# Performance work log

Hardware: AMD Instinct MI355X
Metric: run time of the kernel (lower is better)

The kernel has to match this reference:

```python
"""Hybrid bidirectional encoder block (Hymba-style parallel head groups).

Each layer:
  n = RMSNorm(h)
  one combined input projection n @ w_in, columns partitioned into
    group A: 2-D neighbourhood attention (NATTEN style) q/k/v, 8 heads x 64
    group B: bidirectional gated linear attention (GLA, chunked) q/k (4 x 64),
             v and output gate r (4 x 128), two rank-16 decay-gate factors
             (one per scan direction)
  h = h + concat(A(n), B(n)) @ w_out
  h = h + squared-ReLU MLP(RMSNorm(h))
final RMSNorm.

Inputs: x (BATCH, SEQ, D_MODEL) float32 plus per-layer parameters stacked on a
leading DEPTH axis. Output: (BATCH, SEQ, D_MODEL).
Tokens form a grid: row = t // GRID_W, col = t % GRID_W.
"""
import jax, jax.numpy as jnp
from jax import lax
import numpy as np

D_MODEL = 1024
BATCH = 2
SEQ = 8192
DEPTH = 1

GRID_W = 64
NA_HEAD_DIM = 64
NA_WIDTH = D_MODEL // 2
NA_HEADS = NA_WIDTH // NA_HEAD_DIM
NA_KH = 8
NA_KW = 16
GLA_HEADS = 4
GLA_VAL_WIDTH = D_MODEL - NA_WIDTH
GLA_DV = GLA_VAL_WIDTH // GLA_HEADS
GLA_DK = GLA_DV // 2
GLA_KEY_WIDTH = GLA_HEADS * GLA_DK
GLA_GATE_RANK = 16
GLA_GATE_NORM = 16.0
GLA_CHUNK = 64
D_MIX = NA_WIDTH + GLA_VAL_WIDTH
D_FF = 4 * D_MODEL
IN_SPLITS = [NA_WIDTH, NA_WIDTH, NA_WIDTH,
             GLA_KEY_WIDTH, GLA_KEY_WIDTH, GLA_VAL_WIDTH, GLA_VAL_WIDTH,
             GLA_GATE_RANK, GLA_GATE_RANK]
D_IN = sum(IN_SPLITS)
EPS = 1e-6


def rmsnorm(x, g):
    xf = x.astype(jnp.float32)
    y = xf * lax.rsqrt(jnp.mean(xf * xf, axis=-1, keepdims=True) + EPS)
    return (y * g.astype(jnp.float32)).astype(x.dtype)


def neighbourhood_attention(q, k, v, rpb):
    """q,k,v: (B, T, H, dh); rpb: (H, 2*NA_KH-1, 2*NA_KW-1). Returns (B, T, H*dh)."""
    B, T, H, dh = q.shape
    R = T // GRID_W
    W = GRID_W
    KH = min(NA_KH, R)
    KW = NA_KW
    grid = lambda t: t.reshape(B, R, W, H, dh).transpose(0, 3, 1, 2, 4)
    qg, kg, vg = grid(q), grid(k), grid(v)
    rows = jnp.arange(R)
    row_start = jnp.clip(rows - KH // 2, 0, R - KH)
    row_idx = row_start[:, None] + jnp.arange(KH)[None, :]
    k_rows = kg[:, :, row_idx]
    v_rows = vg[:, :, row_idx]
    scores = jnp.einsum('bhrqd,bhrikd->bhrqik', qg, k_rows).astype(jnp.float32)
    scores = scores * (dh ** -0.5)
    dr_idx = row_idx - rows[:, None] + (NA_KH - 1)
    cols = jnp.arange(W)
    dc = cols[None, :] - cols[:, None]
    dc_idx = jnp.clip(dc, -(KW - 1), KW - 1) + (KW - 1)
    bias = rpb.astype(jnp.float32)[:, dr_idx[:, None, :, None], dc_idx[None, :, None, :]]
    col_start = jnp.clip(cols - KW // 2, 0, W - KW)
    in_win = (cols[None, :] >= col_start[:, None]) & (cols[None, :] < col_start[:, None] + KW)
    scores = jnp.where(in_win[None, None, None, :, None, :], scores + bias[None], -jnp.inf)
    p = jax.nn.softmax(scores.reshape(B, H, R, W, KH * W), axis=-1).reshape(B, H, R, W, KH, W)
    out = jnp.einsum('bhrqik,bhrikd->bhrqd', p.astype(v.dtype), v_rows)
    return out.transpose(0, 2, 3, 1, 4).reshape(B, T, H * dh)


def gla_chunked(q, k, v, log_a, strict):
    """One-direction chunked GLA. q,k,log_a: (B,H,T,dk); v: (B,H,T,dv).
    o_i = q_i^T S_i with S_i = sum_{j<=i (or j<i if strict)} (prod_{m=j+1..i} a_m) k_j v_j^T."""
    B, H, T, dk = q.shape
    dv = v.shape[-1]
    C = GLA_CHUNK
    N = T // C
    q = q.reshape(B, H, N, C, dk)
    k = k.reshape(B, H, N, C, dk)
    v = v.reshape(B, H, N, C, dv)
    b = jnp.cumsum(log_a.reshape(B, H, N, C, dk), axis=-2)
    q_dec = q * jnp.exp(b)
    k_inv = k * jnp.exp(-b)
    mask = jnp.tril(jnp.ones((C, C), dtype=bool), k=-1 if strict else 0)
    A = jnp.where(mask, jnp.einsum('bhnid,bhnjd->bhnij', q_dec, k_inv), 0.0)
    o_intra = jnp.einsum('bhnij,bhnje->bhnie', A, v)
    b_last = b[..., -1:, :]
    contrib = jnp.einsum('bhncd,bhnce->bhnde', k * jnp.exp(b_last - b), v)
    decay = jnp.exp(b_last[..., 0, :])

    def step(S, inp):
        g, c = inp
        return g[..., None] * S + c, S

    S0 = jnp.zeros((B, H, dk, dv), dtype=contrib.dtype)
    _, S_prev = lax.scan(step, S0, (jnp.moveaxis(decay, 2, 0), jnp.moveaxis(contrib, 2, 0)))
    S_prev = jnp.moveaxis(S_prev, 0, 2)
    o = o_intra + jnp.einsum('bhncd,bhnde->bhnce', q_dec, S_prev)
    return o.reshape(B, H, T, dv)


def bidirectional_gla(q, k, v, r, z_f, z_b, gu_f, gb_f, gu_b, gb_b, norm_g):
    """q,k: (B,T,Hk*dk); v,r: (B,T,H*dv); z_*: (B,T,rank). Returns (B,T,H*dv)."""
    B, T, _ = q.shape
    bhtd = lambda t, d: t.reshape(B, T, GLA_HEADS, d).transpose(0, 2, 1, 3)
    qh = bhtd(q, GLA_DK) * (GLA_DK ** -0.5)
    kh = bhtd(k, GLA_DK)
    vh = bhtd(v, GLA_DV)
    log_a_f = jax.nn.log_sigmoid((z_f @ gu_f + gb_f).astype(jnp.float32)) / GLA_GATE_NORM
    log_a_b = jax.nn.log_sigmoid((z_b @ gu_b + gb_b).astype(jnp.float32)) / GLA_GATE_NORM
    la_f = bhtd(log_a_f, GLA_DK)
    la_b = bhtd(log_a_b, GLA_DK)
    fwd = gla_chunked(qh, kh, vh, la_f, strict=False)
    flip = lambda t: jnp.flip(t, axis=2)
    bwd = flip(gla_chunked(flip(qh), flip(kh), flip(vh), flip(la_b), strict=True))
    o = (fwd + bwd).astype(v.dtype).transpose(0, 2, 1, 3)
    o = rmsnorm(o, norm_g) * jax.nn.silu(r.reshape(B, T, GLA_HEADS, GLA_DV))
    return o.reshape(B, T, GLA_VAL_WIDTH)


def hybrid_mixer(h, ln_g, w_in, rpb, gu_f, gb_f, gu_b, gb_b, norm_g, w_out):
    B, T, _ = h.shape
    n = rmsnorm(h, ln_g)
    proj = n @ w_in
    offsets = [int(o) for o in np.cumsum(IN_SPLITS)[:-1]]
    qa, ka, va, qg, kg, vg, rg, zf, zb = jnp.split(proj, offsets, axis=-1)
    na_heads = lambda t: t.reshape(B, T, NA_HEADS, NA_HEAD_DIM)
    y_na = neighbourhood_attention(na_heads(qa), na_heads(ka), na_heads(va), rpb)
    y_gla = bidirectional_gla(qg, kg, vg, rg, zf, zb, gu_f, gb_f, gu_b, gb_b, norm_g)
    return jnp.concatenate([y_na, y_gla], axis=-1) @ w_out


def sqrelu_mlp(h, ln_g, w1, w2):
    u = rmsnorm(h, ln_g) @ w1
    return jnp.square(jax.nn.relu(u)) @ w2


def setup_inputs(seed: int = 0) -> dict:
    key = jax.random.key(seed)
    ks = jax.random.split(key, 16)
    nrm = lambda k, shape, s: jax.random.normal(k, shape, jnp.float32) * s
    L = DEPTH
    return {
        "x": nrm(ks[0], (BATCH, SEQ, D_MODEL), 1.0),
        "ln_mix_g": 1.0 + nrm(ks[1], (L, D_MODEL), 0.02),
        "w_in": nrm(ks[2], (L, D_MODEL, D_IN), D_MODEL ** -0.5),
        "na_rpb": nrm(ks[3], (L, NA_HEADS, 2 * NA_KH - 1, 2 * NA_KW - 1), 0.02),
        "gla_gate_up_fwd": nrm(ks[4], (L, GLA_GATE_RANK, GLA_KEY_WIDTH), GLA_GATE_RANK ** -0.5),
        "gla_gate_bias_fwd": nrm(ks[5], (L, GLA_KEY_WIDTH), 0.1),
        "gla_gate_up_bwd": nrm(ks[6], (L, GLA_GATE_RANK, GLA_KEY_WIDTH), GLA_GATE_RANK ** -0.5),
        "gla_gate_bias_bwd": nrm(ks[7], (L, GLA_KEY_WIDTH), 0.1),
        "gla_norm_g": 1.0 + nrm(ks[8], (L, GLA_DV), 0.02),
        "w_out": nrm(ks[9], (L, D_MIX, D_MODEL), D_MIX ** -0.5),
        "ln_ff_g": 1.0 + nrm(ks[10], (L, D_MODEL), 0.02),
        "w_ff1": nrm(ks[11], (L, D_MODEL, D_FF), D_MODEL ** -0.5),
        "w_ff2": nrm(ks[12], (L, D_FF, D_MODEL), D_FF ** -0.5),
        "ln_final_g": 1.0 + nrm(ks[13], (D_MODEL,), 0.02),
    }


def reference(x, ln_mix_g, w_in, na_rpb, gla_gate_up_fwd, gla_gate_bias_fwd,
              gla_gate_up_bwd, gla_gate_bias_bwd, gla_norm_g, w_out,
              ln_ff_g, w_ff1, w_ff2, ln_final_g):
    h = x
    for l in range(DEPTH):
        h = h + hybrid_mixer(h, ln_mix_g[l], w_in[l], na_rpb[l],
                             gla_gate_up_fwd[l], gla_gate_bias_fwd[l],
                             gla_gate_up_bwd[l], gla_gate_bias_bwd[l],
                             gla_norm_g[l], w_out[l])
        h = h + sqrelu_mlp(h, ln_ff_g[l], w_ff1[l], w_ff2[l])
    return rmsnorm(h, ln_final_g)
```

## Files before the change

kernel.hip:

```cpp
#include <hip/hip_runtime.h>
#include <hip/hip_cooperative_groups.h>
#include <cstdio>
#include <cstdint>
#include <cmath>
namespace cg = cooperative_groups;
namespace pg8 {
#define PG8_LAS __attribute__((address_space(3)))
typedef unsigned short bf16_t;
typedef short bf16x8 __attribute__((ext_vector_type(8)));
typedef float f32x4 __attribute__((ext_vector_type(4)));
typedef unsigned u32x4 __attribute__((ext_vector_type(4)));
constexpr int BM = 256, BK = 64, HALF = 128, HTB = HALF * BK * 2  , STAGE_BYTES = 8 * HTB, NXCD = 8, WGM = 8;

__host__ __device__ __forceinline__ int lds_byte(int r, int c) { const int st = (r >> 4) * 2 + (c >> 5), rr = r & 15, cc = c & 31, ob = rr * 64 + cc * 2; return st * 1024 + (ob ^ (((ob >> 9) & 1) << 5)); }
__host__ __device__ __forceinline__ void stage_rc(int b, int& R, int& C) { const int st = b / 1024, sb = b % 1024, swz = sb ^ (((sb >> 9) & 1) << 5); R = (st >> 1) * 16 + swz / 64; C = (st & 1) * 32 + (swz % 64) / 2; }
__host__ __device__ __forceinline__ int perm32(int rho) { const int n = rho >> 4, i = rho & 15; return 8 * (i >> 2) + 4 * n + (i & 3); }

struct Unit { int pm, pn; };
struct Gemm { const bf16_t* A; const bf16_t* Bt; int M, N, K; };

struct StaticOrder {
    int nM, nN, nwg, G, c;
    __host__ __device__ void init(int M, int N, int G_, int c_) { nM = M / BM; nN = N / BM; nwg = nM * nN; G = G_; c = c_; }
    __host__ __device__ bool next(int i, Unit& u) const {
// ... 223 lines not shown
        for (int t = 0; t < nt; t += 2) {
            const bool last = (t == nt - 2);
            const char* a1 = cA + (size_t)(t + 1) * kstep;
            const char* a2 = last ? nA : cA + (size_t)(t + 2) * kstep; const char* b2 = last ? nB : cB + (size_t)(t + 2) * kstep;
            const char* a3 = a2 + kstep; const char* b3 = b2 + kstep;
            if (last && has_next) S.a_ready(nxt);
            if constexpr (SP2) {
            PG8_LDB(B0, 0, 0); PG8_LDB(B1, 0, 1); PG8_SCHED; PG8_LDA(At, 0, 0); PG8_STAGE(PG8_SA(1, 1), a1 + hstep, voffA);
            PG8_WAIT_V(8); PG8_WAIT_L(0); PG8_BAR; PG8_MMA(0, 0, At, B0); PG8_MMA(0, 1, At, B1); PG8_BAR; PG8_SCHED;
            PG8_LDA(At, 0, 1); PG8_STAGE(PG8_SB(0, 0), b2, voffB); PG8_STAGE(PG8_SB(0, 1), b2 + hstep, voffB); PG8_STAGE(PG8_SA(0, 0), a2, voffA);
            PG8_WAIT_V(8); PG8_WAIT_L(0); PG8_BAR; PG8_MMA(1, 0, At, B0); PG8_MMA(1, 1, At, B1); PG8_BAR; PG8_SCHED;
            PG8_LDB(B0, 1, 0); PG8_LDB(B1, 1, 1); PG8_SCHED; PG8_LDA(At, 1, 0); PG8_STAGE(PG8_SA(0, 1), a2 + hstep, voffA);
            PG8_WAIT_V(8); PG8_WAIT_L(0); PG8_BAR; PG8_MMA(0, 0, At, B0); PG8_MMA(0, 1, At, B1); PG8_BAR; PG8_SCHED;
            PG8_LDA(At, 1, 1); PG8_STAGE(PG8_SB(1, 0), b3, voffB); PG8_STAGE(PG8_SB(1, 1), b3 + hstep, voffB); PG8_STAGE(PG8_SA(1, 0), a3, voffA);
            PG8_WAIT_V(8); PG8_WAIT_L(0); PG8_BAR; PG8_MMA(1, 0, At, B0); PG8_MMA(1, 1, At, B1); PG8_BAR; PG8_SCHED;
            } else {
            PG8_LDB(B0, 0, 0); PG8_SCHED; PG8_LDA(At, 0, 0); PG8_STAGE(PG8_SA(1, 1), a1 + hstep, voffA);
            PG8_WAIT_L(8); PG8_BAR; PG8_WAIT_L(0); PG8_MMA(0, 0, At, B0); PG8_BAR; PG8_SCHED;
            PG8_LDB(B1, 0, 1); PG8_STAGE(PG8_SB(0, 0), b2, voffB);
            PG8_BAR; PG8_WAIT_L(0); PG8_MMA(0, 1, At, B1); PG8_BAR;
            PG8_LDA(At, 0, 1); PG8_STAGE(PG8_SA(0, 0), a2, voffA);
            PG8_BAR; PG8_WAIT_L(0); PG8_MMA(1, 0, At, B0); PG8_BAR; PG8_SCHED;
            PG8_STAGE(PG8_SB(0, 1), b2 + hstep, voffB);
            PG8_WAIT_V(6); PG8_BAR; PG8_MMA(1, 1, At, B1); PG8_BAR;
            PG8_LDB(B0, 1, 0); PG8_SCHED; PG8_LDA(At, 1, 0); PG8_STAGE(PG8_SA(0, 1), a2 + hstep, voffA);
            PG8_WAIT_L(8); PG8_BAR; PG8_WAIT_L(0); PG8_MMA(0, 0, At, B0); PG8_BAR; PG8_SCHED;
            PG8_LDB(B1, 1, 1); PG8_STAGE(PG8_SB(1, 0), b3, voffB);
            PG8_BAR; PG8_WAIT_L(0); PG8_MMA(0, 1, At, B1); PG8_BAR;
            PG8_LDA(At, 1, 1); PG8_STAGE(PG8_SA(1, 0), a3, voffA);
            PG8_BAR; PG8_WAIT_L(0); PG8_MMA(1, 0, At, B0); PG8_BAR; PG8_SCHED;
            PG8_STAGE(PG8_SB(1, 1), b3 + hstep, voffB);
            PG8_WAIT_V(6); PG8_BAR; PG8_MMA(1, 1, At, B1); PG8_BAR;
            }
        }
        if constexpr (ALIGN_EPI) { if (wr == 0) PG8_BAR; }
        if constexpr (!Epi::AFTER_DRAIN) { E(acc, cur, wr, wc, fr, fq); S.done(cur); }
        if (!has_next) break;
#pragma unroll
        for (int a = 0; a < 2; ++a)
#pragma unroll
            for (int b = 0; b < 2; ++b)
#pragma unroll
                for (int m = 0; m < 4; ++m)
#pragma unroll
                    for (int n = 0; n < 2; ++n) acc[a][b][m][n] = (f32x4){0.f, 0.f, 0.f, 0.f};
        cur = nxt; cA = nA; cB = nB; ++ui;
        if constexpr (ALIGN_EPI) { if (wr == 1) PG8_BAR; }
    }
    PG8_WAIT_V(0);
    if constexpr (!ALIGN_EPI) { if (wr == 0) PG8_BAR; }
    PG8_BAR;
    if constexpr (Epi::AFTER_DRAIN) { E.fused(acc, cur, wr, wc, fr, fq, lds, wid, lane); S.done(cur); }
#undef PG8_SA
#undef PG8_SB
#undef PG8_STAGE
#undef PG8_LDA
#undef PG8_LDB
#undef PG8_MMA
#undef PG8_WAIT_V
#undef PG8_WAIT_L
#undef PG8_BAR
#undef PG8_SCHED
}
}
#define GAS __attribute__((address_space(1)))
#define LAS __attribute__((address_space(3)))
typedef unsigned short bf16;
typedef unsigned v4u __attribute__((ext_vector_type(4)));
typedef unsigned v2u __attribute__((ext_vector_type(2)));
typedef float f32x4 __attribute__((ext_vector_type(4)));
typedef short bf16x8 __attribute__((ext_vector_type(8)));
typedef short s16x4 __attribute__((ext_vector_type(4)));

constexpr int NWAVES = 8, NTHR = 512;
constexpr int T = 8192, D = 1024, M = 16384, NPROJ = 3072, DIN = 3104, FF = 4096;
constexpr float EPS = 1e-6f;
constexpr int C_QA = 0, C_KA = 512, C_VA = 1024, C_QG = 1536, C_KG = 1792, C_VG = 2048, C_RG = 2560;

constexpr size_t MiB = 1u << 20;
constexpr size_t WS_SS2 = 0, WS_SS3 = 65536, WS_BAR = 131072, WS_PCNT = 131072 + 16384, WS_ZERO_BYTES = 32768, WS_DEC = 262144, WS_Z = 1 * MiB;
constexpr size_t WS_WIN = 4 * MiB, WS_WO = 11 * MiB, WS_W1 = 13 * MiB, WS_W2 = 21 * MiB;
constexpr size_t WS_XN = 32 * MiB, WS_Y = 32 * MiB, WS_PROJ = 64 * MiB, WS_CON = 160 * MiB, WS_SP = 224 * MiB;
constexpr size_t WS_HB = 64 * MiB, WS_ACT = 96 * MiB, WS_END = 256 * MiB;
constexpr int LDS_BYTES = 155648;

__device__ __forceinline__ unsigned f2bf(float f) { unsigned u = __builtin_bit_cast(unsigned, f); return (u + 0x7fffu + ((u >> 16) & 1u)) >> 16; }
__device__ __forceinline__ unsigned pk2(float lo, float hi) { return f2bf(lo) | (f2bf(hi) << 16); }
__device__ __forceinline__ float bf2f(unsigned short h) { return __builtin_bit_cast(float, (unsigned)h << 16); }
__device__ __forceinline__ float wave_sum(float v) {
#pragma unroll
    for (int o = 1; o < 64; o <<= 1) v += __shfl_xor(v, o);
    return v;
}
__device__ __forceinline__ f32x4 mfma16(bf16x8 x, bf16x8 y, f32x4 c) { return __builtin_amdgcn_mfma_f32_16x16x32_bf16(x, y, c, 0, 0, 0); }
typedef short v4i16_t __attribute__((ext_vector_type(4)));
__device__ __forceinline__ s16x4 tr4(const LAS unsigned char* p) { return __builtin_bit_cast(s16x4, __builtin_amdgcn_ds_read_tr16_b64_v4i16((LAS v4i16_t*)p)); }
__device__ __forceinline__ bf16x8 cat8(s16x4 a, s16x4 b) { bf16x8 r; r[0] = a[0]; r[1] = a[1]; r[2] = a[2]; r[3] = a[3]; r[4] = b[0]; r[5] = b[1]; r[6] = b[2]; r[7] = b[3]; return r; }
__device__ __forceinline__ bf16x8 pack8(f32x4 a, f32x4 b) {
    v4u w; w.x = pg8::cvt_pk_bf16(a[0], a[1]); w.y = pg8::cvt_pk_bf16(a[2], a[3]); w.z = pg8::cvt_pk_bf16(b[0], b[1]); w.w = pg8::cvt_pk_bf16(b[2], b[3]);
    return __builtin_bit_cast(bf16x8, w);
}

struct Frame {
    LAS unsigned char* lds;
    int tid, lane, wave, vcu, G;
};

__device__ __forceinline__ void p0_transpose_item(const float* W, int K, int N, bf16* WT, const float* gk, LAS float* scr, int item, int lane) {
    const int nblk = N / 32, kb = item / nblk, nb = item % nblk, k0 = 64 * kb, n0 = 32 * nb;
#pragma unroll 8
    for (int i = 0; i < 32; ++i) { const int kk = 2 * i + (lane >> 5); float v = W[(size_t)(k0 + kk) * N + n0 + (lane & 31)]; if (gk) v *= gk[k0 + kk]; scr[kk * 33 + (lane & 31)] = v; }
    asm volatile("s_waitcnt lgkmcnt(0)" ::: "memory");
    const int c = lane & 7;
#pragma unroll
    for (int j = 0; j < 4; ++j) { const int n = (lane >> 3) + 8 * j; const LAS float* s = scr + (8 * c) * 33 + n;
        v4u o; o.x = pk2(s[0 * 33], s[1 * 33]); o.y = pk2(s[2 * 33], s[3 * 33]); o.z = pk2(s[4 * 33], s[5 * 33]); o.w = pk2(s[6 * 33], s[7 * 33]);
        *(v4u*)(WT + (size_t)(n0 + n) * K + k0 + 8 * c) = o; }
    asm volatile("s_waitcnt lgkmcnt(0)" ::: "memory");
}
__device__ __forceinline__ void phase_prologue(const Frame& F, const float* x, const float* g_mix, const float* w_in, const float* w_out, const float* g_ff, const float* w1, const float* w2, unsigned char* ws) {
    LAS float* scr = (LAS float*)(F.lds + F.wave * 16384);
    const int gw = F.vcu * NWAVES + F.wave, NGW = F.G * NWAVES;
    constexpr int I_IN = (D / 64) * (DIN / 32), I_O = (D / 64) * (D / 32), I_1 = (D / 64) * (FF / 32), I_2 = (FF / 64) * (D / 32);
    constexpr int NITEMS = I_IN + I_O + I_1 + I_2;
    for (int it = gw; it < NITEMS; it += NGW) {
        int r = it;
        if (r < I_IN) { p0_transpose_item(w_in, D, DIN, (bf16*)(ws + WS_WIN), nullptr, scr, r, F.lane); continue; } r -= I_IN;
        if (r < I_O) { p0_transpose_item(w_out, D, D, (bf16*)(ws + WS_WO), nullptr, scr, r, F.lane); continue; } r -= I_O;
        if (r < I_1) { p0_transpose_item(w1, D, FF, (bf16*)(ws + WS_W1), g_ff, scr, r, F.lane); continue; } r -= I_1;
        p0_transpose_item(w2, FF, D, (bf16*)(ws + WS_W2), nullptr, scr, r, F.lane);
    }
    { float* ss = (float*)(ws + WS_SS2); for (int i = (F.vcu * NTHR + F.tid); i < 2 * M; i += F.G * NTHR) ss[i] = 0.f; }
    bf16* XN = (bf16*)(ws + WS_XN);
    f32x4 gv[4];
#pragma unroll
    for (int j = 0; j < 4; ++j) gv[j] = ((const f32x4*)g_mix)[F.lane + 64 * j];
    for (int m = gw; m < M; m += NGW) {
        const f32x4* xr = (const f32x4*)(x + (size_t)m * D) + F.lane;
        f32x4 v[4]; float s = 0.f;
#pragma unroll
        for (int j = 0; j < 4; ++j) { v[j] = xr[64 * j]; s += (v[j].x * v[j].x + v[j].y * v[j].y) + (v[j].z * v[j].z + v[j].w * v[j].w); }
        const float rs = 1.0f / sqrtf(wave_sum(s) * (1.f / D) + EPS);
        unsigned long long* o8 = (unsigned long long*)(XN + (size_t)m * D) + F.lane;
#pragma unroll
        for (int j = 0; j < 4; ++j) { const f32x4 o = v[j] * rs * gv[j]; o8[64 * j] = (unsigned long long)pk2(o.x, o.y) | ((unsigned long long)pk2(o.z, o.w) << 32); }
    }
}

__device__ __forceinline__ void phase_z(const Frame& F, const bf16* XN, const bf16* Wz, float* Z) {
    const int fr = F.lane & 15, fq = F.lane >> 4, mt = F.wave & 3, nt = F.wave >> 2;
    for (int rb = F.vcu; rb < M / 64; rb += F.G) {
        const bf16* ap = XN + (size_t)(rb * 64 + mt * 16 + fr) * D + 8 * fq;
        const bf16* bp = Wz + (size_t)(nt * 16 + fr) * D + 8 * fq;
        f32x4 acc = {0.f, 0.f, 0.f, 0.f};
#pragma unroll 8
        for (int ks = 0; ks < D / 32; ++ks) { const bf16x8 a = *(const bf16x8*)(ap + ks * 32), b = *(const bf16x8*)(bp + ks * 32); acc = mfma16(b, a, acc); }
        *(f32x4*)(Z + (size_t)(rb * 64 + mt * 16 + fr) * 32 + nt * 16 + 4 * fq) = acc;
    }
}

constexpr int NA_STR = 144, NA_K_OFF = 0, NA_V_OFF = 512 * NA_STR, NA_RPB_OFF = 2 * 512 * NA_STR;
__device__ __forceinline__ void natten_compute(const Frame& F, const bf16x8 (&qf)[2], bf16* Y, int b, int h, int r, int rs) {
    LAS unsigned char* lds = F.lds;
    const size_t tokq0 = (size_t)b * T + r * 64;
    const int fr = F.lane & 15, fq = F.lane >> 4, jq = F.wave & 3, dh = F.wave >> 2;
    const int wc0 = (jq == 0) ? 0 : (jq == 1) ? 8 : (jq == 2) ? 24 : 32;
    f32x4 s[16];
#pragma unroll
    for (int i = 0; i < 8; ++i)
#pragma unroll
        for (int ct = 0; ct < 2; ++ct) {
            const LAS unsigned char* kp = lds + NA_K_OFF + (((rs + i) & 7) * 64 + wc0 + 16 * ct + fr) * NA_STR + fq * 16;
            const bf16x8 k0 = *(const LAS bf16x8*)kp, k1 = *(const LAS bf16x8*)(kp + 64);
            f32x4 a = {0.f, 0.f, 0.f, 0.f}; a = mfma16(k0, qf[0], a); a = mfma16(k1, qf[1], a); s[i * 2 + ct] = a; }
    const int cq = 16 * jq + fr, cs = min(max(cq - 8, 0), 48);
    const LAS float* rp = (const LAS float*)(lds + NA_RPB_OFF);
    float mx = -INFINITY;
#pragma unroll
    for (int i = 0; i < 8; ++i) { const int dr = rs + i - r + 7;
#pragma unroll
        for (int ct = 0; ct < 2; ++ct)
#pragma unroll
            for (int e = 0; e < 4; ++e) { const int ck = wc0 + 16 * ct + 4 * fq + e; const bool in = (ck >= cs) && (ck < cs + 16);
                const int dc = min(max(ck - cq + 15, 0), 30);
                const float v = in ? s[i * 2 + ct][e] * 0.125f + rp[dr * 31 + dc] : -INFINITY; s[i * 2 + ct][e] = v; mx = fmaxf(mx, v); } }
    mx = fmaxf(mx, __shfl_xor(mx, 16)); mx = fmaxf(mx, __shfl_xor(mx, 32));
    float l = 0.f;
#pragma unroll
    for (int t = 0; t < 16; ++t)
#pragma unroll
        for (int e = 0; e < 4; ++e) { const float p = __expf(s[t][e] - mx); s[t][e] = p; l += p; }
    l += __shfl_xor(l, 16); l += __shfl_xor(l, 32);
    f32x4 o[2] = {{0.f, 0.f, 0.f, 0.f}, {0.f, 0.f, 0.f, 0.f}};
#pragma unroll
    for (int i = 0; i < 8; ++i) { const bf16x8 pb = pack8(s[2 * i], s[2 * i + 1]);
#pragma unroll
        for (int dt = 0; dt < 2; ++dt) { const int d0 = 32 * dh + 16 * dt;
            const LAS unsigned char* vp = lds + NA_V_OFF + (((rs + i) & 7) * 64 + wc0 + 4 * fq + (fr >> 2)) * NA_STR + (d0 + 4 * (fr & 3)) * 2;
            const bf16x8 x = cat8(tr4(vp), tr4(vp + 16 * NA_STR)); o[dt] = mfma16(x, pb, o[dt]); } }
    const float inv = 1.0f / l;
#pragma unroll
    for (int dt = 0; dt < 2; ++dt) { v2u w; w.x = pg8::cvt_pk_bf16(o[dt][0] * inv, o[dt][1] * inv); w.y = pg8::cvt_pk_bf16(o[dt][2] * inv, o[dt][3] * inv);
        *(v2u*)(Y + (tokq0 + 16 * jq + fr) * D + h * 64 + 32 * dh + 16 * dt + 4 * fq) = w; }
}
__device__ __forceinline__ void natten_wg(const Frame& F, const bf16* PROJ, const float* rpb, bf16* Y, int wgi) {
    LAS unsigned char* lds = F.lds;
    const int bh = wgi >> 4, r0 = 8 * (wgi & 15), h = bh & 7, b = bh >> 3;
    const int fr = F.lane & 15, fq = F.lane >> 4, jq = F.wave & 3;
    const bf16* qbase = PROJ + ((size_t)b * T + 16 * jq + fr) * NPROJ + C_QA + h * 64 + 8 * fq;
    bf16x8 qf[2], qn[2];
    { const bf16* qp = qbase + (size_t)r0 * 64 * NPROJ; qf[0] = *(const bf16x8*)qp; qf[1] = *(const bf16x8*)(qp + 32); }
    { const int rs0 = min(max(r0 - 4, 0), 120);
#pragma unroll
      for (int it = 0; it < 8; ++it) { const int id = F.tid + NTHR * it, key = id >> 3, ch = id & 7, row = rs0 + (key >> 6), col = key & 63;
        const bf16* src = PROJ + ((size_t)b * T + row * 64 + col) * NPROJ + C_KA + h * 64 + ch * 8;
        const v4u kv = *(const v4u*)src, vv = *(const v4u*)(src + (C_VA - C_KA));
        const int o = ((row & 7) * 64 + col) * NA_STR + ch * 16;
        *(LAS v4u*)(lds + NA_K_OFF + o) = kv; *(LAS v4u*)(lds + NA_V_OFF + o) = vv; } }
    if (F.tid < 465) ((LAS float*)(lds + NA_RPB_OFF))[F.tid] = rpb[h * 465 + F.tid];
    __syncthreads();
    for (int rr = 0; rr < 8; ++rr) {
        const int r = r0 + rr, rs = min(max(r - 4, 0), 120), rsn = min(max(r - 3, 0), 120);
        const bool more = rr < 7, slide = more && (rsn != rs);
        v4u nk = {0u, 0u, 0u, 0u}, nv = {0u, 0u, 0u, 0u};
        if (more) { const bf16* qp = qbase + (size_t)(r + 1) * 64 * NPROJ; qn[0] = *(const bf16x8*)qp; qn[1] = *(const bf16x8*)(qp + 32); }
        if (slide) { const int col = F.tid >> 3, ch = F.tid & 7; const bf16* src = PROJ + ((size_t)b * T + (rsn + 7) * 64 + col) * NPROJ + C_KA + h * 64 + ch * 8; nk = *(const v4u*)src; nv = *(const v4u*)(src + (C_VA - C_KA)); }
        natten_compute(F, qf, Y, b, h, r, rs);
        __syncthreads();
        if (slide) { const int col = F.tid >> 3, ch = F.tid & 7, o = ((((rsn + 7) & 7) * 64) + col) * NA_STR + ch * 16; *(LAS v4u*)(lds + NA_K_OFF + o) = nk; *(LAS v4u*)(lds + NA_V_OFF + o) = nv; }
        if (more) { qf[0] = qn[0]; qf[1] = qn[1]; }
        __syncthreads();
    }
}

constexpr int GL_Z = 0, GL_GU = 8192, GL_GB = 16384, GL_GT = 16896, GL_I0 = 20992;
constexpr int IS = 144, IMG = 64 * IS;
constexpr int VS = 272, VIMG = 64 * VS;
constexpr int GL_QF = GL_I0, GL_QB = GL_I0 + IMG, GL_KF = GL_I0 + 2 * IMG, GL_KB = GL_I0 + 3 * IMG, GL_V = GL_I0 + 4 * IMG, GL_SF = GL_V + VIMG, GL_SB = GL_SF + VIMG;
static_assert(GL_SB + VIMG <= LDS_BYTES, "GLA LDS map");
__device__ __forceinline__ float logsig(float x) { return fminf(x, 0.f) - __logf(1.0f + __expf(-fabsf(x))); }

__device__ __forceinline__ void gla_gate(const Frame& F, const float* Z, const float* guf, const float* gbf, const float* gub, const float* gbb, int h, size_t t0,
                                         float (&bf)[8], float (&bb)[8], float& totf, float& totb) {
    LAS unsigned char* lds = F.lds; const int tid = F.tid, d = tid & 63, g = F.wave;
    *(LAS f32x4*)(lds + GL_Z + tid * 16) = *(const f32x4*)(Z + t0 * 32 + tid * 4);
    { const int idx = tid * 4, dir = idx >> 10, rr = (idx >> 6) & 15, dd = idx & 63; const float* src = (dir ? gub : guf) + rr * 256 + h * 64 + dd; *(LAS f32x4*)(lds + GL_GU + idx * 4) = *(const f32x4*)src; }
    if (tid < 128) { const int dir = tid >> 6, dd = tid & 63; ((LAS float*)(lds + GL_GB))[tid] = (dir ? gbb : gbf)[h * 64 + dd]; }
    __syncthreads();
    const LAS float* Zl = (const LAS float*)(lds + GL_Z); const LAS float* GU = (const LAS float*)(lds + GL_GU); const LAS float* GB = (const LAS float*)(lds + GL_GB);
    float uf[16], ub[16];
#pragma unroll
    for (int rr = 0; rr < 16; ++rr) { uf[rr] = GU[rr * 64 + d]; ub[rr] = GU[1024 + rr * 64 + d]; }
    const float gf0 = GB[d], gb0 = GB[64 + d];
    float laf[8], lab[8];
#pragma unroll
    for (int j = 0; j < 8; ++j) { const int c = 8 * g + j; float pf = gf0, pb = gb0;
#pragma unroll
        for (int r4 = 0; r4 < 4; ++r4) { const f32x4 zf = *(const LAS f32x4*)(Zl + c * 32 + 4 * r4), zb = *(const LAS f32x4*)(Zl + c * 32 + 16 + 4 * r4);
#pragma unroll
            for (int e = 0; e < 4; ++e) { pf += zf[e] * uf[4 * r4 + e]; pb += zb[e] * ub[4 * r4 + e]; } }
        laf[j] = logsig(pf) * (1.0f / 16.0f); lab[j] = logsig(pb) * (1.0f / 16.0f); }
    float run = 0.f;
#pragma unroll
    for (int j = 0; j < 8; ++j) { run += laf[j]; bf[j] = run; }
    float runb = 0.f;
#pragma unroll
    for (int j = 7; j >= 0; --j) { runb += lab[j]; bb[j] = runb; }
    LAS float* GT = (LAS float*)(lds + GL_GT);
    GT[g * 64 + d] = run; GT[512 + g * 64 + d] = runb;
    __syncthreads();
    float of = 0.f, ob = 0.f; totf = 0.f; totb = 0.f;
#pragma unroll
    for (int gp = 0; gp < 8; ++gp) { const float a = GT[gp * 64 + d], c = GT[512 + gp * 64 + d]; totf += a; totb += c; if (gp < g) of += a; if (gp > g) ob += c; }
#pragma unroll
    for (int j = 0; j < 8; ++j) { bf[j] += of; bb[j] += ob; }
}
__device__ __forceinline__ void stage_img128(LAS unsigned char* dst, const bf16* src, size_t row_stride, int tid) {
#pragma unroll
    for (int it = 0; it < 2; ++it) { const int id = tid + NTHR * it, row = id >> 4, ch = id & 15; *(LAS v4u*)(dst + row * VS + ch * 16) = *(const v4u*)(src + (size_t)row * row_stride + ch * 8); }
}

__device__ __forceinline__ void gla_a_unit(const Frame& F, const bf16* PROJ, const float* Z, const float* guf, const float* gbf, const float* gub, const float* gbb, float* CON, float* DEC, bf16* IMGS, int unit) {
    LAS unsigned char* lds = F.lds; const int tid = F.tid, d = tid & 63, g = F.wave;
    const int n = unit & 127, bh = unit >> 7, h = bh & 3, b = bh >> 2; const size_t t0 = (size_t)b * T + 64 * n;
    unsigned short kraw[8], qraw[8];
#pragma unroll
    for (int j = 0; j < 8; ++j) { const bf16* p = PROJ + (t0 + 8 * g + j) * NPROJ + h * 64 + d; qraw[j] = p[C_QG]; kraw[j] = p[C_KG]; }
    stage_img128(lds + GL_V, PROJ + t0 * NPROJ + C_VG + h * 128, NPROJ, tid);
    float bf[8], bb[8], totf, totb;
    gla_gate(F, Z, guf, gbf, gub, gbb, h, t0, bf, bb, totf, totb);
    const float decf = __expf(totf), decb = __expf(totb);
    bf16* im = IMGS + (size_t)unit * 16384 + d;
#pragma unroll
    for (int j = 0; j < 8; ++j) { const float k = bf2f(kraw[j]), q = bf2f(qraw[j]) * 0.125f; const int c = 8 * g + j;
        const float ef = __expf(bf[j]), eb = __expf(bb[j]), rf = 1.0f / ef, rb = 1.0f / eb, kif = k * rf, kib = k * rb;
        *(LAS unsigned short*)(lds + GL_KF + c * IS + d * 2) = (unsigned short)f2bf(kif * decf);
        *(LAS unsigned short*)(lds + GL_KB + c * IS + d * 2) = (unsigned short)f2bf(kib * decb);
        im[c * 64] = (bf16)f2bf(q * ef); im[4096 + c * 64] = (bf16)f2bf(kif); im[8192 + c * 64] = (bf16)f2bf(q * eb); im[12288 + c * 64] = (bf16)f2bf(kib); }
    if (g == 0) { DEC[(size_t)unit * 64 + d] = decf; DEC[(size_t)(1024 + unit) * 64 + d] = decb; }
    __syncthreads();
    const int fr = F.lane & 15, fq = F.lane >> 4, dir = F.wave >> 2, dt = F.wave & 3;
    const LAS unsigned char* kimg = lds + (dir ? GL_KB : GL_KF);
    bf16x8 yk[2];
#pragma unroll
    for (int s = 0; s < 2; ++s) { const LAS unsigned char* p = kimg + (32 * s + 4 * fq + (fr >> 2)) * IS + (16 * dt + 4 * (fr & 3)) * 2; yk[s] = cat8(tr4(p), tr4(p + 16 * IS)); }
    float* cbase = CON + ((size_t)(dir * 1024 + unit) * 64 + 16 * dt + fr) * 128 + 4 * fq;
#pragma unroll
    for (int et = 0; et < 8; ++et) { f32x4 acc = {0.f, 0.f, 0.f, 0.f};
#pragma unroll
        for (int s = 0; s < 2; ++s) { const LAS unsigned char* p = lds + GL_V + (32 * s + 4 * fq + (fr >> 2)) * VS + (16 * et + 4 * (fr & 3)) * 2; acc = mfma16(cat8(tr4(p), tr4(p + 16 * VS)), yk[s], acc); }
        *(f32x4*)(cbase + 16 * et) = acc; }
    __syncthreads();
// ... 113 lines not shown

__device__ __forceinline__ unsigned xb_ld(unsigned* p)              { return __hip_atomic_load(p, __ATOMIC_RELAXED, __HIP_MEMORY_SCOPE_AGENT); }
__device__ __forceinline__ unsigned xb_add(unsigned* p, unsigned v) { return __hip_atomic_fetch_add(p, v, __ATOMIC_RELAXED, __HIP_MEMORY_SCOPE_AGENT); }
__device__ __forceinline__ unsigned xb_xcc_id() { return (unsigned)__builtin_amdgcn_s_getreg((3 << 11) | 20) & 0xFu; }
#define XB_SPIN(cond, bar) do { unsigned _sp = 0; while (cond) { __builtin_amdgcn_s_sleep(1); \
    if ((++_sp & 255u) == 0u) { if (xb_ld(&(bar)[XB_TMO])) break; if (_sp > XB_SPIN_CAP) { atomicAdd(&(bar)[XB_TMO], 1u); break; } } } } while (0)

struct XcdBarrier {
    unsigned* bar; unsigned x;
    volatile LAS unsigned* st;
};

__device__ __forceinline__ XcdBarrier xcd_barrier_post(unsigned* bar, volatile LAS unsigned* st) {
    XcdBarrier b; b.bar = bar; b.x = xb_xcc_id(); b.st = st;
    if (threadIdx.x == 0) (void)xb_add(&bar[XB_XCNT(b.x)], 1u);
    return b;
}
__device__ __forceinline__ void xcd_barrier_complete(unsigned* bar, unsigned x, unsigned& nloc, unsigned& nx) {
    const unsigned G = gridDim.x * gridDim.y * gridDim.z;
    unsigned sum, cnt, mine, sp = 0u;
    for (;;) {
        sum = 0u; cnt = 0u; mine = 0u;
#pragma unroll
        for (unsigned j = 0; j < 16; ++j) { const unsigned c = xb_ld(&bar[XB_XCNT(j)]); sum += c; cnt += (c > 0u) ? 1u : 0u; mine = (j == x) ? c : mine; }
        if (sum == G) break;
        __builtin_amdgcn_s_sleep(1);
        if ((++sp & 255u) == 0u) { if (xb_ld(&bar[XB_TMO])) break; if (sp > XB_SPIN_CAP) { atomicAdd(&bar[XB_TMO], 1u); break; } }
    }
    nloc = mine > 0u ? mine : 1u; nx = cnt > 0u ? cnt : 1u;
}

__device__ __forceinline__ void xcd_barrier(const XcdBarrier& b) {
    asm volatile("s_waitcnt vmcnt(0)" ::: "memory");
    __syncthreads();
    if (threadIdx.x == 0) {
        unsigned* bar = b.bar;
        __builtin_amdgcn_s_waitcnt(0);
        unsigned nloc = b.st[0], nx = b.st[1];
        if (nloc == 0u) { xcd_barrier_complete(bar, b.x, nloc, nx); b.st[0] = nloc; b.st[1] = nx; }
        const unsigned old = xb_add(&bar[XB_XSUB(b.x)], 1u);
        const unsigned gen = old / nloc;
        if (old + 1u == (gen + 1u) * nloc) {
            __builtin_amdgcn_fence(__ATOMIC_RELEASE, "agent");
            asm volatile("s_waitcnt vmcnt(0)" ::: "memory");
            const unsigned og = xb_add(&bar[XB_TOP], 1u);
            const unsigned tg = og / nx;
            if (og + 1u == (tg + 1u) * nx) xb_add(&bar[XB_TOPGEN], 1u);
            else XB_SPIN(xb_ld(&bar[XB_TOPGEN]) == tg, bar);
            __builtin_amdgcn_fence(__ATOMIC_ACQUIRE, "agent");
            xb_add(&bar[XB_XGEN(b.x)], 1u);
            asm volatile("s_waitcnt vmcnt(0)" ::: "memory");
        } else {
            XB_SPIN(xb_ld(&bar[XB_XGEN(b.x)]) == gen, bar);
            __builtin_amdgcn_fence(__ATOMIC_ACQUIRE, "agent");
            asm volatile("s_waitcnt vmcnt(0)" ::: "memory");
        }
    }
    __syncthreads();
}
#ifndef MK_DUP
#define MK_DUP 0
#endif
struct Args { const float* in[14]; float* out; unsigned char* ws; int lo, hi; };
constexpr int NPHASE = 9;
__global__ void __launch_bounds__(NTHR, 2) mk_fwd(Args a) {
    extern __shared__ __attribute__((aligned(16))) unsigned char lds_raw[];
    Frame F; F.lds = (LAS unsigned char*)lds_raw; F.tid = threadIdx.x; F.lane = F.tid & 63; F.wave = __builtin_amdgcn_readfirstlane(F.tid >> 6);
    F.G = gridDim.x; { const int bx = blockIdx.x; F.vcu = (F.G % 8 == 0) ? (bx % 8) * (F.G / 8) + bx / 8 : bx; }
    unsigned char* ws = a.ws;
    const float* x = a.in[0];
    bf16* XN = (bf16*)(ws + WS_XN); bf16* Yb = (bf16*)(ws + WS_Y); bf16* PROJ = (bf16*)(ws + WS_PROJ); bf16* HB = (bf16*)(ws + WS_HB); bf16* ACT = (bf16*)(ws + WS_ACT);
    float* Z = (float*)(ws + WS_Z); float* CON = (float*)(ws + WS_CON); float* DEC = (float*)(ws + WS_DEC); bf16* SP = (bf16*)(ws + WS_SP);
    float* SS2 = (float*)(ws + WS_SS2); float* SS3 = (float*)(ws + WS_SS3);
    const int lo = a.lo, hi = a.hi;
#define IN(k) (lo <= (k) && (k) < hi)
#define SEAM(k) do { if (IN(k) && IN((k) + 1)) xcd_barrier(bar); } while (0)
    volatile LAS unsigned* MISC = (volatile LAS unsigned*)(F.lds + LDS_BYTES - 64);
    if (F.tid < 16) MISC[F.tid] = 0u;
    __syncthreads();
    unsigned* barw = (unsigned*)(ws + WS_BAR);
    if (a.lo < 0) cg::this_grid().sync();
    XcdBarrier bar; bar.bar = barw; bar.x = 0; bar.st = nullptr;
    if (hi - lo > 1) bar = xcd_barrier_post(barw, MISC + 8);
    if (IN(0)) phase_prologue(F, x, a.in[1], a.in[2], a.in[9], a.in[10], a.in[11], a.in[12], ws);
    SEAM(0);
    for (int rep_ = 0; rep_ < 1 + ((MK_DUP >> 1) & 1); ++rep_) if (IN(1)) {
        pg8::Gemm g{XN, (const bf16*)(ws + WS_WIN), M, NPROJ, D}; pg8::StaticOrder S; S.init(M, NPROJ, F.G, (int)blockIdx.x);
        pg8::EpiProj E{PROJ, NPROJ};
        pg8::gemm_phase<pg8::EpiProj, pg8::StaticOrder, true, true>(F.lds, g, S, E);
        phase_z(F, XN, (const bf16*)(ws + WS_WIN) + (size_t)NPROJ * D, Z);
    }
    SEAM(1);
    for (int rep_ = 0; rep_ < 1 + ((MK_DUP >> 2) & 1); ++rep_) if (IN(2)) {
        for (int rep2_ = 0; rep2_ < 1 + ((MK_DUP >> 9) & 1); ++rep2_)
        for (int u = F.vcu; u < 1024; u += F.G) gla_a_unit(F, PROJ, Z, a.in[4], a.in[5], a.in[6], a.in[7], CON, DEC, (bf16*)a.out, u);
        for (int rep2_ = 0; rep2_ < 1 + ((MK_DUP >> 10) & 1); ++rep2_)
        for (int w = F.vcu; w < 256; w += F.G) natten_wg(F, PROJ, a.in[3], Yb, w);
    }
    SEAM(2);
    for (int rep_ = 0; rep_ < 1 + ((MK_DUP >> 3) & 1); ++rep_) if (IN(3)) phase_scan(F, CON, DEC, SP);
    SEAM(3);
    for (int rep_ = 0; rep_ < 1 + ((MK_DUP >> 4) & 1); ++rep_) if (IN(4)) phase_gla_c(F, PROJ, SP, (const bf16*)a.out, a.in[8], Yb);
    SEAM(4);
    if (IN(5)) {
        pg8::Gemm g{Yb, (const bf16*)(ws + WS_WO), M, D, D}; pg8::StaticOrder S; S.init(M, D, F.G, (int)blockIdx.x);
        pg8::EpiResB E{x, HB, SS2, D};
        pg8::gemm_phase<pg8::EpiResB, pg8::StaticOrder, false, true>(F.lds, g, S, E);
    }
    SEAM(5);
    for (int rep_ = 0; rep_ < 1 + ((MK_DUP >> 6) & 1); ++rep_) if (IN(6)) {
        pg8::Gemm g{HB, (const bf16*)(ws + WS_W1), M, FF, D}; pg8::StaticOrder S; S.init(M, FF, F.G, (int)blockIdx.x);
        pg8::EpiFF1 E{ACT, FF, SS2, 1.0f / D, EPS};
        pg8::gemm_phase<pg8::EpiFF1, pg8::StaticOrder, true, true>(F.lds, g, S, E);
    }
    SEAM(6);
    if (IN(7)) {
        pg8::Gemm g{ACT, (const bf16*)(ws + WS_W2), M, D, FF}; pg8::StaticOrder S; S.init(M, D, F.G, (int)blockIdx.x);
        const int fuse = (F.G == 256 && hi - lo > 1) ? 1 : 0;
        pg8::EpiResNormB E{HB, a.out, SS3, (unsigned*)(ws + WS_PCNT), a.in[13], D, fuse, 8u * (D / 256), 1.0f / D, EPS};
        pg8::gemm_phase<pg8::EpiResNormB, pg8::StaticOrder, false, true>(F.lds, g, S, E);
    }
    if (!(F.G == 256 && hi - lo > 1)) {
        SEAM(7);
        if (IN(8)) phase_final(F, a.out, SS3, a.in[13]);
    }
#undef IN
#undef SEAM
}

#ifndef MK_ONE_LAUNCH
#define MK_ONE_LAUNCH 1
#endif
extern "C" void kernel_launch(void* const* d_in, const int* in_sizes, int n_in, void* d_out, int out_size, void* d_ws, size_t ws_size, hipStream_t stream) {
    static int grid = 0;
    if (grid == 0) {
        if (n_in != 14 || out_size != M * D || ws_size < WS_END) { fprintf(stderr, "kernel_launch: unexpected shapes (n_in %d out %d ws %zu)\n", n_in, out_size, ws_size); grid = -1; return; }
        int dev = 0, cus = 0, per_cu = 0;
        hipGetDevice(&dev); hipDeviceGetAttribute(&cus, hipDeviceAttributeMultiprocessorCount, dev);
        if (hipFuncSetAttribute((const void*)mk_fwd, hipFuncAttributeMaxDynamicSharedMemorySize, LDS_BYTES) != hipSuccess) { fprintf(stderr, "kernel_launch: hipFuncSetAttribute failed\n"); grid = -1; return; }
        if (hipOccupancyMaxActiveBlocksPerMultiprocessor(&per_cu, (const void*)mk_fwd, NTHR, LDS_BYTES) != hipSuccess || per_cu < 1) { fprintf(stderr, "kernel_launch: occupancy query says %d\n", per_cu); per_cu = 1; }
        (void)hipGetLastError();
        grid = cus * 1;
    }
    if (grid < 0) return;
    Args a{};
    for (int i = 0; i < 14; ++i) a.in[i] = (const float*)d_in[i];
    a.out = (float*)d_out; a.ws = (unsigned char*)d_ws;
#if MK_ONE_LAUNCH
    if (hipMemsetAsync((char*)d_ws + WS_BAR, 0, WS_ZERO_BYTES, stream) != hipSuccess) { fprintf(stderr, "kernel_launch: memset of the barrier words failed\n"); return; }
    a.lo = 0; a.hi = NPHASE;
    void* args[] = {&a};
    hipError_t e = hipLaunchCooperativeKernel((const void*)mk_fwd, dim3(grid), dim3(NTHR), args, LDS_BYTES, stream);
    if (e != hipSuccess) fprintf(stderr, "cooperative launch failed: %s (grid %d)\n", hipGetErrorString(e), grid);
#else
    for (int p = 0; p < NPHASE; ++p) { a.lo = p; a.hi = p + 1; hipLaunchKernelGGL(mk_fwd, dim3(grid), dim3(NTHR), LDS_BYTES, stream, a); }
#endif
}
```

Measured before the change: 655.9 us.

## Split natten key rows across wave pairs with LDS softmax merge

Neighbourhood attention now splits the 8 key rows between two wave groups (4 rows each) instead of splitting the head dimension. Each group computes the full 64-wide output over its half of the rows, and the partial max, sum and output are merged through an LDS exchange buffer with a flash-style rescale. The intent is to halve the QK^T score work per wave, since the old layout recomputed all scores in both head-dim halves. The V tile gets a separate padded stride and LDS use grows. This adds an extra __syncthreads and an exchange round-trip per row, and leaves the half-idle kh==1 waves during the write. Debug MK_DUP duplication hooks are also rearranged; they are compiled out by default.

```diff
diff --git a/kernel.hip b/kernel.hip
--- a/kernel.hip
+++ b/kernel.hip
@@ -329,7 +329,7 @@
 constexpr size_t WS_WIN = 4 * MiB, WS_WO = 11 * MiB, WS_W1 = 13 * MiB, WS_W2 = 21 * MiB;
 constexpr size_t WS_XN = 32 * MiB, WS_Y = 32 * MiB, WS_PROJ = 64 * MiB, WS_CON = 160 * MiB, WS_SP = 224 * MiB;
 constexpr size_t WS_HB = 64 * MiB, WS_ACT = 96 * MiB, WS_END = 256 * MiB;
-constexpr int LDS_BYTES = 155648;
+constexpr int LDS_BYTES = 163840;
 
 __device__ __forceinline__ unsigned f2bf(float f) { unsigned u = __builtin_bit_cast(unsigned, f); return (u + 0x7fffu + ((u >> 16) & 1u)) >> 16; }
 __device__ __forceinline__ unsigned pk2(float lo, float hi) { return f2bf(lo) | (f2bf(hi) << 16); }
@@ -406,49 +406,66 @@
     }
 }
 
-constexpr int NA_STR = 144, NA_K_OFF = 0, NA_V_OFF = 512 * NA_STR, NA_RPB_OFF = 2 * 512 * NA_STR;
+constexpr int NA_STR = 144, NA_VSTR = 136, NA_K_OFF = 0, NA_V_OFF = 512 * NA_STR, NA_RPB_OFF = NA_V_OFF + 512 * NA_VSTR, NA_X_OFF = NA_RPB_OFF + 1872, NA_X_PAIR = 18 * 256;
+static_assert(NA_X_OFF + 4 * NA_X_PAIR <= LDS_BYTES - 64, "natten LDS map");
 __device__ __forceinline__ void natten_compute(const Frame& F, const bf16x8 (&qf)[2], bf16* Y, int b, int h, int r, int rs) {
     LAS unsigned char* lds = F.lds;
     const size_t tokq0 = (size_t)b * T + r * 64;
-    const int fr = F.lane & 15, fq = F.lane >> 4, jq = F.wave & 3, dh = F.wave >> 2;
+    const int fr = F.lane & 15, fq = F.lane >> 4, jq = F.wave & 3, kh = F.wave >> 2;
     const int wc0 = (jq == 0) ? 0 : (jq == 1) ? 8 : (jq == 2) ? 24 : 32;
-    f32x4 s[16];
-#pragma unroll
-    for (int i = 0; i < 8; ++i)
+    f32x4 s[8];
+#pragma unroll
+    for (int il = 0; il < 4; ++il)
 #pragma unroll
         for (int ct = 0; ct < 2; ++ct) {
-            const LAS unsigned char* kp = lds + NA_K_OFF + (((rs + i) & 7) * 64 + wc0 + 16 * ct + fr) * NA_STR + fq * 16;
+            const LAS unsigned char* kp = lds + NA_K_OFF + (((rs + 4 * kh + il) & 7) * 64 + wc0 + 16 * ct + fr) * NA_STR + fq * 16;
             const bf16x8 k0 = *(const LAS bf16x8*)kp, k1 = *(const LAS bf16x8*)(kp + 64);
-            f32x4 a = {0.f, 0.f, 0.f, 0.f}; a = mfma16(k0, qf[0], a); a = mfma16(k1, qf[1], a); s[i * 2 + ct] = a; }
+            f32x4 a = {0.f, 0.f, 0.f, 0.f}; a = mfma16(k0, qf[0], a); a = mfma16(k1, qf[1], a); s[il * 2 + ct] = a; }
     const int cq = 16 * jq + fr, cs = min(max(cq - 8, 0), 48);
     const LAS float* rp = (const LAS float*)(lds + NA_RPB_OFF);
     float mx = -INFINITY;
 #pragma unroll
-    for (int i = 0; i < 8; ++i) { const int dr = rs + i - r + 7;
+    for (int il = 0; il < 4; ++il) { const int dr = rs + 4 * kh + il - r + 7;
 #pragma unroll
         for (int ct = 0; ct < 2; ++ct)
 #pragma unroll
             for (int e = 0; e < 4; ++e) { const int ck = wc0 + 16 * ct + 4 * fq + e; const bool in = (ck >= cs) && (ck < cs + 16);
                 const int dc = min(max(ck - cq + 15, 0), 30);
-                const float v = in ? s[i * 2 + ct][e] * 0.125f + rp[dr * 31 + dc] : -INFINITY; s[i * 2 + ct][e] = v; mx = fmaxf(mx, v); } }
+                const float v = in ? s[il * 2 + ct][e] * 0.125f + rp[dr * 31 + dc] : -INFINITY; s[il * 2 + ct][e] = v; mx = fmaxf(mx, v); } }
     mx = fmaxf(mx, __shfl_xor(mx, 16)); mx = fmaxf(mx, __shfl_xor(mx, 32));
     float l = 0.f;
 #pragma unroll
-    for (int t = 0; t < 16; ++t)
+    for (int t = 0; t < 8; ++t)
 #pragma unroll
         for (int e = 0; e < 4; ++e) { const float p = __expf(s[t][e] - mx); s[t][e] = p; l += p; }
     l += __shfl_xor(l, 16); l += __shfl_xor(l, 32);
-    f32x4 o[2] = {{0.f, 0.f, 0.f, 0.f}, {0.f, 0.f, 0.f, 0.f}};
-#pragma unroll
-    for (int i = 0; i < 8; ++i) { const bf16x8 pb = pack8(s[2 * i], s[2 * i + 1]);
-#pragma unroll
-        for (int dt = 0; dt < 2; ++dt) { const int d0 = 32 * dh + 16 * dt;
-            const LAS unsigned char* vp = lds + NA_V_OFF + (((rs + i) & 7) * 64 + wc0 + 4 * fq + (fr >> 2)) * NA_STR + (d0 + 4 * (fr & 3)) * 2;
-            const bf16x8 x = cat8(tr4(vp), tr4(vp + 16 * NA_STR)); o[dt] = mfma16(x, pb, o[dt]); } }
-    const float inv = 1.0f / l;
-#pragma unroll
-    for (int dt = 0; dt < 2; ++dt) { v2u w; w.x = pg8::cvt_pk_bf16(o[dt][0] * inv, o[dt][1] * inv); w.y = pg8::cvt_pk_bf16(o[dt][2] * inv, o[dt][3] * inv);
-        *(v2u*)(Y + (tokq0 + 16 * jq + fr) * D + h * 64 + 32 * dh + 16 * dt + 4 * fq) = w; }
+    f32x4 o[4];
+#pragma unroll
+    for (int dt = 0; dt < 4; ++dt) o[dt] = (f32x4){0.f, 0.f, 0.f, 0.f};
+#pragma unroll
+    for (int il = 0; il < 4; ++il) { const bf16x8 pb = pack8(s[2 * il], s[2 * il + 1]);
+#pragma unroll
+        for (int dt = 0; dt < 4; ++dt) {
+            const LAS unsigned char* vp = lds + NA_V_OFF + (((rs + 4 * kh + il) & 7) * 64 + wc0 + 4 * fq + (fr >> 2)) * NA_VSTR + (16 * dt + 4 * (fr & 3)) * 2;
+            const bf16x8 x = cat8(tr4(vp), tr4(vp + 16 * NA_VSTR)); o[dt] = mfma16(x, pb, o[dt]); } }
+    LAS float* xch = (LAS float*)(lds + NA_X_OFF + jq * NA_X_PAIR) + F.lane;
+    if (kh == 1) {
+#pragma unroll
+        for (int dt = 0; dt < 4; ++dt)
+#pragma unroll
+            for (int e = 0; e < 4; ++e) xch[(dt * 4 + e) * 64] = o[dt][e];
+        xch[16 * 64] = mx; xch[17 * 64] = l;
+    }
+    __syncthreads();
+    if (kh == 0) {
+        const float m1 = xch[16 * 64], l1 = xch[17 * 64], m = fmaxf(mx, m1), a0 = __expf(mx - m), a1 = __expf(m1 - m), inv = 1.0f / (a0 * l + a1 * l1), c0 = a0 * inv, c1 = a1 * inv;
+#pragma unroll
+        for (int dt = 0; dt < 4; ++dt) { float ov[4];
+#pragma unroll
+            for (int e = 0; e < 4; ++e) ov[e] = o[dt][e] * c0 + xch[(dt * 4 + e) * 64] * c1;
+            v2u w; w.x = pg8::cvt_pk_bf16(ov[0], ov[1]); w.y = pg8::cvt_pk_bf16(ov[2], ov[3]);
+            *(v2u*)(Y + (tokq0 + 16 * jq + fr) * D + h * 64 + 16 * dt + 4 * fq) = w; }
+    }
 }
 __device__ __forceinline__ void natten_wg(const Frame& F, const bf16* PROJ, const float* rpb, bf16* Y, int wgi) {
     LAS unsigned char* lds = F.lds;
@@ -462,8 +479,8 @@
       for (int it = 0; it < 8; ++it) { const int id = F.tid + NTHR * it, key = id >> 3, ch = id & 7, row = rs0 + (key >> 6), col = key & 63;
         const bf16* src = PROJ + ((size_t)b * T + row * 64 + col) * NPROJ + C_KA + h * 64 + ch * 8;
         const v4u kv = *(const v4u*)src, vv = *(const v4u*)(src + (C_VA - C_KA));
-        const int o = ((row & 7) * 64 + col) * NA_STR + ch * 16;
-        *(LAS v4u*)(lds + NA_K_OFF + o) = kv; *(LAS v4u*)(lds + NA_V_OFF + o) = vv; } }
+        const int kk = (row & 7) * 64 + col;
+        *(LAS v4u*)(lds + NA_K_OFF + kk * NA_STR + ch * 16) = kv; *(LAS v2u*)(lds + NA_V_OFF + kk * NA_VSTR + ch * 16) = (v2u){vv.x, vv.y}; *(LAS v2u*)(lds + NA_V_OFF + kk * NA_VSTR + ch * 16 + 8) = (v2u){vv.z, vv.w}; } }
     if (F.tid < 465) ((LAS float*)(lds + NA_RPB_OFF))[F.tid] = rpb[h * 465 + F.tid];
     __syncthreads();
     for (int rr = 0; rr < 8; ++rr) {
@@ -474,7 +491,8 @@
         if (slide) { const int col = F.tid >> 3, ch = F.tid & 7; const bf16* src = PROJ + ((size_t)b * T + (rsn + 7) * 64 + col) * NPROJ + C_KA + h * 64 + ch * 8; nk = *(const v4u*)src; nv = *(const v4u*)(src + (C_VA - C_KA)); }
         natten_compute(F, qf, Y, b, h, r, rs);
         __syncthreads();
-        if (slide) { const int col = F.tid >> 3, ch = F.tid & 7, o = ((((rsn + 7) & 7) * 64) + col) * NA_STR + ch * 16; *(LAS v4u*)(lds + NA_K_OFF + o) = nk; *(LAS v4u*)(lds + NA_V_OFF + o) = nv; }
+        if (slide) { const int col = F.tid >> 3, ch = F.tid & 7, kk = (((rsn + 7) & 7) * 64) + col; *(LAS v4u*)(lds + NA_K_OFF + kk * NA_STR + ch * 16) = nk;
+            *(LAS v2u*)(lds + NA_V_OFF + kk * NA_VSTR + ch * 16) = (v2u){nv.x, nv.y}; *(LAS v2u*)(lds + NA_V_OFF + kk * NA_VSTR + ch * 16 + 8) = (v2u){nv.z, nv.w}; }
         if (more) { qf[0] = qn[0]; qf[1] = qn[1]; }
         __syncthreads();
     }
@@ -754,14 +772,22 @@
     if (a.lo < 0) cg::this_grid().sync();
     XcdBarrier bar; bar.bar = barw; bar.x = 0; bar.st = nullptr;
     if (hi - lo > 1) bar = xcd_barrier_post(barw, MISC + 8);
-    if (IN(0)) phase_prologue(F, x, a.in[1], a.in[2], a.in[9], a.in[10], a.in[11], a.in[12], ws);
+    for (int rep_ = 0; rep_ < 1 + (MK_DUP & 1); ++rep_) if (IN(0)) phase_prologue(F, x, a.in[1], a.in[2], a.in[9], a.in[10], a.in[11], a.in[12], ws);
     SEAM(0);
-    for (int rep_ = 0; rep_ < 1 + ((MK_DUP >> 1) & 1); ++rep_) if (IN(1)) {
+    if (IN(1)) {
         pg8::Gemm g{XN, (const bf16*)(ws + WS_WIN), M, NPROJ, D}; pg8::StaticOrder S; S.init(M, NPROJ, F.G, (int)blockIdx.x);
         pg8::EpiProj E{PROJ, NPROJ};
         pg8::gemm_phase<pg8::EpiProj, pg8::StaticOrder, true, true>(F.lds, g, S, E);
         phase_z(F, XN, (const bf16*)(ws + WS_WIN) + (size_t)NPROJ * D, Z);
     }
+#if (MK_DUP >> 1) & 1
+    if (IN(1)) {
+        pg8::Gemm g{XN, (const bf16*)(ws + WS_WIN), M, NPROJ, D}; pg8::StaticOrder S; S.init(M, NPROJ, F.G, (int)blockIdx.x);
+        pg8::EpiProj E{PROJ, NPROJ};
+        pg8::gemm_phase<pg8::EpiProj, pg8::StaticOrder, true, true>(F.lds, g, S, E);
+        phase_z(F, XN, (const bf16*)(ws + WS_WIN) + (size_t)NPROJ * D, Z);
+    }
+#endif
     SEAM(1);
     for (int rep_ = 0; rep_ < 1 + ((MK_DUP >> 2) & 1); ++rep_) if (IN(2)) {
         for (int rep2_ = 0; rep2_ < 1 + ((MK_DUP >> 9) & 1); ++rep2_)
@@ -776,19 +802,35 @@
     SEAM(4);
     if (IN(5)) {
         pg8::Gemm g{Yb, (const bf16*)(ws + WS_WO), M, D, D}; pg8::StaticOrder S; S.init(M, D, F.G, (int)blockIdx.x);
+#if (MK_DUP >> 5) & 1
+        { pg8::EpiResB E0{x, HB, (float*)(ws + WS_DEC), D}; pg8::gemm_phase<pg8::EpiResB, pg8::StaticOrder, false, true>(F.lds, g, S, E0); }
+#endif
         pg8::EpiResB E{x, HB, SS2, D};
         pg8::gemm_phase<pg8::EpiResB, pg8::StaticOrder, false, true>(F.lds, g, S, E);
     }
     SEAM(5);
-    for (int rep_ = 0; rep_ < 1 + ((MK_DUP >> 6) & 1); ++rep_) if (IN(6)) {
+    if (IN(6)) {
         pg8::Gemm g{HB, (const bf16*)(ws + WS_W1), M, FF, D}; pg8::StaticOrder S; S.init(M, FF, F.G, (int)blockIdx.x);
         pg8::EpiFF1 E{ACT, FF, SS2, 1.0f / D, EPS};
         pg8::gemm_phase<pg8::EpiFF1, pg8::StaticOrder, true, true>(F.lds, g, S, E);
     }
+#if (MK_DUP >> 6) & 1
+    if (IN(6)) {
+        pg8::Gemm g{HB, (const bf16*)(ws + WS_W1), M, FF, D}; pg8::StaticOrder S; S.init(M, FF, F.G, (int)blockIdx.x);
+        pg8::EpiFF1 E{ACT, FF, SS2, 1.0f / D, EPS};
+        pg8::gemm_phase<pg8::EpiFF1, pg8::StaticOrder, true, true>(F.lds, g, S, E);
+    }
+#endif
     SEAM(6);
+#if (MK_DUP >> 11) & 1
+    for (int k_ = 0; k_ < 8; ++k_) xcd_barrier(bar);
+#endif
     if (IN(7)) {
         pg8::Gemm g{ACT, (const bf16*)(ws + WS_W2), M, D, FF}; pg8::StaticOrder S; S.init(M, D, F.G, (int)blockIdx.x);
         const int fuse = (F.G == 256 && hi - lo > 1) ? 1 : 0;
+#if (MK_DUP >> 7) & 1
+        { pg8::EpiResNormB E0{HB, a.out, (float*)(ws + WS_DEC), (unsigned*)(ws + WS_PCNT), a.in[13], D, 0, 8u * (D / 256), 1.0f / D, EPS}; pg8::gemm_phase<pg8::EpiResNormB, pg8::StaticOrder, false, true>(F.lds, g, S, E0); }
+#endif
         pg8::EpiResNormB E{HB, a.out, SS3, (unsigned*)(ws + WS_PCNT), a.in[13], D, fuse, 8u * (D / 256), 1.0f / D, EPS};
         pg8::gemm_phase<pg8::EpiResNormB, pg8::StaticOrder, false, true>(F.lds, g, S, E);
     }
```

Result: faster. 636.7 us (-2.9%).
